# Kernel tuning notes

Measured on AMD Instinct MI355X. Metric: run time of the kernel, lower is better.

The kernel has to match this reference:

```python
import jax
import jax.numpy as jnp
from jax import lax

D_MODEL = 1024
BATCH = 2
SEQ = 8192
DEPTH = 1

GRID_W = 64
CTX_LEN = 256
N_DIR = 2
RET_HEADS = 4
RET_DK = 128
RET_DV = 128
RET_WIDTH = RET_HEADS * RET_DV
RET_CHUNK = 128
RWKV_HEADS = 8
RWKV_N = 64
RWKV_WIDTH = RWKV_HEADS * RWKV_N
DECAY_LORA = 32
AAA_LORA = 32
GATE_LORA = 96
D_FF = 2816
N_MOD = 9
ROPE_BASE = 10000.0
NORM_EPS = 1e-6
RET_GN_EPS = 1e-5
RWKV_GN_EPS = 64e-5
IN_SPLITS = (RET_WIDTH, 2 * RET_WIDTH, 3 * RET_WIDTH, 4 * RET_WIDTH,
             4 * RET_WIDTH + RWKV_WIDTH, 4 * RET_WIDTH + 2 * RWKV_WIDTH, 4 * RET_WIDTH + 3 * RWKV_WIDTH,
             4 * RET_WIDTH + 3 * RWKV_WIDTH + D_MODEL)
IN_WIDTH = 4 * RET_WIDTH + 3 * RWKV_WIDTH + 2 * D_MODEL


def rms_norm(x, g):
    xf = x.astype(jnp.float32)
    y = xf * lax.rsqrt(jnp.mean(xf * xf, axis=-1, keepdims=True) + NORM_EPS)
    return (y * g.astype(jnp.float32)).astype(x.dtype)


def modulate(t, shift, scale):
    return t * (1.0 + scale) + shift


def swiglu(t, w_gate, w_up, w_down):
    return (jax.nn.silu(t @ w_gate) * (t @ w_up)) @ w_down


def split_heads(t, n_heads):
    return t.reshape(t.shape[:-1] + (n_heads, t.shape[-1] // n_heads))


def head_norm(y, eps):
    mu = jnp.mean(y, axis=-1, keepdims=True)
    var = jnp.mean(jnp.square(y - mu), axis=-1, keepdims=True)
    return (y - mu) * lax.rsqrt(var + eps)


def centred_shift(z):
    zp = jnp.pad(z, ((0, 0), (1, 1), (0, 0)))
    return 0.5 * (zp[:, :-2] + zp[:, 2:])


def axial_rope(t, rows, cols):
    half = t.shape[-1] // 2
    n_freq = half // 2
    inv = ROPE_BASE ** (-jnp.arange(n_freq, dtype=jnp.float32) / n_freq)

    def rot(z, pos):
        ang = pos.astype(jnp.float32)[:, None] * inv[None, :]
        cos = jnp.cos(ang)[None, :, None, :]
        sin = jnp.sin(ang)[None, :, None, :]
        z1, z2 = z[..., :n_freq], z[..., n_freq:]
        return jnp.concatenate([z1 * cos - z2 * sin, z1 * sin + z2 * cos], axis=-1)

    return jnp.concatenate([rot(t[..., :half], rows), rot(t[..., half:], cols)], axis=-1)


def retention_chunks(q, k, v, log_gamma, state0):
    nd, bsz, length, nh, _ = q.shape
    n_chunks = length // RET_CHUNK
    idx = jnp.arange(RET_CHUNK)
    diff = idx[:, None] - idx[None, :]
    mask = diff[None] >= jnp.arange(nd)[:, None, None]
    lg = log_gamma[:, :, None, None]
    expo = jnp.where(mask[:, None], diff.astype(jnp.float32)[None, None], 0.0)
    intra = jnp.where(mask[:, None], jnp.exp(expo * lg), 0.0)
    idx_f = idx.astype(jnp.float32)
    dq = jnp.exp((idx_f + 1.0)[None, None, :] * log_gamma[:, :, None])
    dkk = jnp.exp((RET_CHUNK - 1.0 - idx_f)[None, None, :] * log_gamma[:, :, None])
    dq_t = jnp.swapaxes(dq, 1, 2)[:, None, :, :, None]
    dk_t = jnp.swapaxes(dkk, 1, 2)[:, None, :, :, None]
    dchunk = jnp.exp(RET_CHUNK * log_gamma)[:, None, :, None, None]

    def to_chunks(t):
        return jnp.moveaxis(t.reshape(nd, bsz, n_chunks, RET_CHUNK, nh, t.shape[-1]), 2, 0)

    def step(state, inp):
        qc, kc, vc = inp
        s = jnp.einsum('zbihd,zbjhd->zbhij', qc, kc) * intra[:, None]
        y = (jnp.einsum('zbhij,zbjhe->zbihe', s, vc)
             + jnp.einsum('zbihd,zbhde->zbihe', qc * dq_t, state))
        state = dchunk * state + jnp.einsum('zbjhd,zbjhe->zbhde', kc * dk_t, vc)
        return state, y

    state, ys = lax.scan(step, state0, (to_chunks(q), to_chunks(k), to_chunks(v)))
    y = jnp.moveaxis(ys, 0, 2).reshape(nd, bsz, length, nh, v.shape[-1])
    return y, state


def retention_segment(q, k, v, log_gamma, state0):
    both = lambda t: jnp.stack([t, jnp.flip(t, 1)])
    y, state = retention_chunks(both(q), both(k), both(v), log_gamma, state0)
    return y[0] + jnp.flip(y[1], 1), state


def retention_readout(y, g_raw):
    bsz, length = y.shape[:2]
    return jax.nn.silu(g_raw.astype(jnp.float32)) * head_norm(y, RET_GN_EPS).reshape(bsz, length, RET_WIDTH)


def rwkv_prepare(u, pr, pk, pv, mu_rkv, mu_x, w0, w1, w2, a0, a1, a2, k_k, k_a):
    f32 = jnp.float32
    u, pr, pk, pv = (t.astype(f32) for t in (u, pr, pk, pv))
    r = pr + mu_rkv[0] * (centred_shift(pr) - pr)
    k = pk + mu_rkv[1] * (centred_shift(pk) - pk)
    v = pv + mu_rkv[2] * (centred_shift(pv) - pv)
    du = centred_shift(u) - u
    xw = u + mu_x[0] * du
    xa = u + mu_x[1] * du
    xg = u + mu_x[2] * du
    w_pre = w0[:, None, None, :] + jnp.einsum('zblr,zrc->zblc', jnp.tanh(jnp.einsum('bld,zdr->zblr', xw, w1)), w2)
    decay = jnp.exp(-jnp.exp(-jax.nn.softplus(-w_pre) - 0.5))
    a = jax.nn.sigmoid(a0[:, None, None, :] + jnp.einsum('zblr,zrc->zblc', jnp.einsum('bld,zdr->zblr', xa, a1), a2))
    kk = split_heads(k * k_k, RWKV_HEADS)
    kk = (kk / jnp.maximum(jnp.sqrt(jnp.sum(kk * kk, axis=-1, keepdims=True)), 1e-12)).reshape(k.shape)
    k_eff = k[None] * (1.0 + (a - 1.0) * k_a)
    b_vec = kk[None] * a
    per_dir = lambda t: split_heads(jnp.stack([t[0], jnp.flip(t[1], 1)]), RWKV_HEADS)
    shared = lambda t: split_heads(jnp.stack([t, jnp.flip(t, 1)]), RWKV_HEADS)
    scan_in = (shared(r), per_dir(decay), per_dir(k_eff), shared(v), shared(-kk), per_dir(b_vec))
    return scan_in, r, k_eff[0], v, xg


def rwkv7_scan(r, w, k, v, a, b, state0):
    is_fwd = (jnp.arange(N_DIR) == 0)[:, None, None, None]

    def step(s, inp):
        rt, wt, kt, vt, at, bt = inp
        sa = jnp.einsum('zbhvk,zbhk->zbhv', s, at)
        s_new = s * wt[..., None, :] + sa[..., :, None] * bt[..., None, :] + vt[..., :, None] * kt[..., None, :]
        y = jnp.where(is_fwd, jnp.einsum('zbhvk,zbhk->zbhv', s_new, rt), jnp.einsum('zbhvk,zbhk->zbhv', s, rt))
        return s_new, y

    xs = tuple(jnp.moveaxis(t, 2, 0) for t in (r, w, k, v, a, b))
    state, ys = lax.scan(step, state0, xs)
    y = jnp.moveaxis(ys, 0, 2)
    return y[0] + jnp.flip(y[1], 1), state


def rwkv_readout(y, r, k, v, xg, g1, g2, r_k, ln_w, ln_b):
    bsz, length = y.shape[:2]
    yn = head_norm(y, RWKV_GN_EPS).reshape(bsz, length, RWKV_WIDTH) * ln_w + ln_b
    bonus = jnp.sum(split_heads(r * k, RWKV_HEADS) * r_k, axis=-1, keepdims=True) * split_heads(v, RWKV_HEADS)
    g = jax.nn.sigmoid(xg @ g1) @ g2
    return (yn + bonus.reshape(bsz, length, RWKV_WIDTH)) * g


def parallel_mixer(uc, ul, rows, cols, w_in, ret_decay_logit, w_ret_o, mu_rkv, mu_x, w0, w1, w2, a0, a1, a2,
                   g1, g2, k_k, k_a, r_k, ln_w, ln_b, w_rwkv_o, w_out, with_ctx_out):
    f32 = jnp.float32
    bsz = ul.shape[0]
    dt = ul.dtype
    c_q, c_k, c_v, c_g, c_r, c_rk, c_rv, c_gret, c_grw = jnp.split(uc @ w_in, IN_SPLITS, axis=-1)
    l_q, l_k, l_v, l_g, l_r, l_rk, l_rv, l_gret, l_grw = jnp.split(ul @ w_in, IN_SPLITS, axis=-1)

    log_gamma = jax.nn.log_sigmoid(ret_decay_logit.astype(f32))
    k_scale = RET_DK ** -0.5
    hd = lambda t: split_heads(t.astype(f32), RET_HEADS)
    ret_state0 = jnp.zeros((N_DIR, bsz, RET_HEADS, RET_DK, RET_DV), f32)
    y_ret_c, ret_state_c = retention_segment(hd(c_q), hd(c_k) * k_scale, hd(c_v), log_gamma, ret_state0)
    y_ret_l, _ = retention_segment(axial_rope(hd(l_q), rows, cols), axial_rope(hd(l_k), rows, cols) * k_scale,
                                   hd(l_v), log_gamma, ret_state_c)

    lora = (mu_rkv, mu_x, w0, w1, w2, a0, a1, a2, k_k, k_a)
    scan_c, r_c, k_c, v_c, xg_c = rwkv_prepare(uc, c_r, c_rk, c_rv, *lora)
    scan_l, r_l, k_l, v_l, xg_l = rwkv_prepare(ul, l_r, l_rk, l_rv, *lora)
    rw_state0 = jnp.zeros((N_DIR, bsz, RWKV_HEADS, RWKV_N, RWKV_N), f32)
    y_rw_c, rw_state_c = rwkv7_scan(*scan_c, rw_state0)
    y_rw_l, _ = rwkv7_scan(*scan_l, rw_state_c)

    def merge(y_ret, g_ret, y_rw, r, k, v, xg, gate_ret, gate_rw):
        ret_out = retention_readout(y_ret, g_ret).astype(dt) @ w_ret_o
        rw_out = rwkv_readout(y_rw, r, k, v, xg, g1, g2, r_k, ln_w, ln_b).astype(dt) @ w_rwkv_o
        return (jax.nn.sigmoid(gate_ret) * ret_out + jax.nn.sigmoid(gate_rw) * rw_out) @ w_out

    out_l = merge(y_ret_l, l_g, y_rw_l, r_l, k_l, v_l, xg_l, l_gret, l_grw)
    if with_ctx_out:
        return out_l, merge(y_ret_c, c_g, y_rw_c, r_c, k_c, v_c, xg_c, c_gret, c_grw)
    return out_l, None


def setup_inputs(seed: int = 0) -> dict:
    key = jax.random.key(seed)
    keys = iter(jax.random.split(key, 48))
    f32 = jnp.float32
    nrm = lambda shape, scale: scale * jax.random.normal(next(keys), shape, f32)
    uni = lambda shape, lo, hi: jax.random.uniform(next(keys), shape, f32, lo, hi)
    L, D = DEPTH, D_MODEL
    p = 2.0 ** (-5.0 - jnp.arange(RET_HEADS, dtype=f32))
    return {
        'x': nrm((BATCH, SEQ, D), 1.0),
        'c': nrm((BATCH, D), 1.0),
        'ctx': nrm((BATCH, CTX_LEN, D), 1.0),
        'c_ctx': nrm((D,), 1.0),
        'w_mod': nrm((L, D, N_MOD * D), 0.5 * D ** -0.5),
        'b_mod': nrm((L, N_MOD * D), 0.02),
        'g_ffn1': 1.0 + nrm((L, D), 0.02),
        'ffn1_w_gate': nrm((L, D, D_FF), D ** -0.5),
        'ffn1_w_up': nrm((L, D, D_FF), D ** -0.5),
        'ffn1_w_down': nrm((L, D_FF, D), D_FF ** -0.5),
        'g_mix': 1.0 + nrm((L, D), 0.02),
        'w_in': nrm((L, D, IN_WIDTH), D ** -0.5),
        'ret_decay_logit': jnp.log((1.0 - p) / p)[None, None, :] + nrm((L, N_DIR, RET_HEADS), 0.1),
        'w_ret_o': nrm((L, RET_WIDTH, D), RET_WIDTH ** -0.5),
        'rwkv_mu_rkv': uni((L, 3, RWKV_WIDTH), 0.0, 1.0),
        'rwkv_mu_x': uni((L, 3, D), 0.0, 1.0),
        'rwkv_w0': uni((L, N_DIR, RWKV_WIDTH), -6.0, 1.0),
        'rwkv_w1': nrm((L, N_DIR, D, DECAY_LORA), D ** -0.5),
        'rwkv_w2': nrm((L, N_DIR, DECAY_LORA, RWKV_WIDTH), 0.5 * DECAY_LORA ** -0.5),
        'rwkv_a0': nrm((L, N_DIR, RWKV_WIDTH), 0.5),
        'rwkv_a1': nrm((L, N_DIR, D, AAA_LORA), D ** -0.5),
# ... rest of the reference not shown
```

## Files before the change

kernel.hip:

```cpp
#include <hip/hip_runtime.h>
#include <hip/hip_cooperative_groups.h>
#include <cstdio>
#include <cstdint>
namespace cg = cooperative_groups;


namespace pg8 {
#define PG8_LAS __attribute__((address_space(3)))
typedef unsigned short bf16_t;
typedef short bf16x8 __attribute__((ext_vector_type(8)));
typedef float f32x4 __attribute__((ext_vector_type(4)));
typedef unsigned u32x4 __attribute__((ext_vector_type(4)));
constexpr int BM = 256, BK = 64, HALF = 128, HTB = HALF * BK * 2  , STAGE_BYTES = 8 * HTB, NXCD = 8, WGM = 8;

__host__ __device__ __forceinline__ int lds_byte(int r, int c) { const int st = (r >> 4) * 2 + (c >> 5), rr = r & 15, cc = c & 31, ob = rr * 64 + cc * 2; return st * 1024 + (ob ^ (((ob >> 9) & 1) << 5)); }
__host__ __device__ __forceinline__ void stage_rc(int b, int& R, int& C) { const int st = b / 1024, sb = b % 1024, swz = sb ^ (((sb >> 9) & 1) << 5); R = (st >> 1) * 16 + swz / 64; C = (st & 1) * 32 + (swz % 64) / 2; }
__host__ __device__ __forceinline__ int perm32(int rho) { const int n = rho >> 4, i = rho & 15; return 8 * (i >> 2) + 4 * n + (i & 3); }

struct Unit { int pm, pn; };
struct Gemm { const bf16_t* A; const bf16_t* Bt; int M, N, K, lda; };

struct StaticOrder {
    int nM, nN, nwg, G, c;
    __host__ __device__ void init(int M, int N, int G_, int c_) { nM = M / BM; nN = N / BM; nwg = nM * nN; G = G_; c = c_; }
// ... 649 lines not shown
    }
    }
    const int pp_start = seg * 256;
#pragma unroll 1
    for (int ci = 0; ci < 16; ++ci) {
        int lane_ = lane0; asm volatile("" : "+v"(lane_));
        const int lane = lane_, l15 = lane & 15, q = lane >> 4, hc = h * 64 + lane;
        const bf16x8* w2p = (const bf16x8*)(ws + WS_W2P) + (size_t)((Z * 8 + h) * 4) * 64 + lane; const bf16x8* a2p = (const bf16x8*)(ws + WS_A2P) + (size_t)((Z * 8 + h) * 4) * 64 + lane;
        const int R0 = rw_row(Z, b, pp_start + 16 * ci);
        {
            const int Rt = R0 + dir * l15;
            const float* hwp = HW + (size_t)Rt * 32 + 8 * q; const float* hap = HA + (size_t)Rt * 32 + 8 * q;
            const bf16x8 hwf = pack8(*(const f32x4*)hwp, *(const f32x4*)(hwp + 4)), haf = pack8(*(const f32x4*)hap, *(const f32x4*)(hap + 4));
#pragma unroll
            for (int ct = 0; ct < 4; ++ct) { const f32x4 z4 = {0.f, 0.f, 0.f, 0.f};
                const f32x4 d = MFMA16(hwf, w2p[64 * ct], z4), d2 = MFMA16(haf, a2p[64 * ct], z4);
                const float w0 = p.in[16][Z * 512 + h * 64 + 16 * ct + l15], a0 = p.in[19][Z * 512 + h * 64 + 16 * ct + l15];
                u32x2 w; w.x = cvtpk(-0.6065306597126334f * sigmoidf_(w0 + d[0]), -0.6065306597126334f * sigmoidf_(w0 + d[1]));
                w.y = cvtpk(-0.6065306597126334f * sigmoidf_(w0 + d[2]), -0.6065306597126334f * sigmoidf_(w0 + d[3]));
                *(LAS u32x2*)(LWB + (16 * ct + l15) * 32 + 8 * q) = w;
                w.x = cvtpk(sigmoidf_(a0 + d2[0]), sigmoidf_(a0 + d2[1])); w.y = cvtpk(sigmoidf_(a0 + d2[2]), sigmoidf_(a0 + d2[3]));
                *(LAS u32x2*)(LAB + (16 * ct + l15) * 32 + 8 * q) = w; }
        }
        const float invl = INVN[(size_t)(R0 + dir * l15) * 8 + h];
        const bool okp = Z ? has_next(R0) : has_prev(R0), okn = Z ? has_prev(R0 - 15) : has_next(R0 + 15);
        unsigned pkw[9], prw_[9], pvw[9];
#pragma unroll
        for (int m = 0; m < 9; ++m) { const bf16* r0 = prw + (size_t)(R0 + dir * (2 * m - 1)) * PLD + hc; const bf16* r1 = prw + (size_t)(R0 + dir * (2 * m)) * PLD + hc;
            const bool ok0 = m > 0 || okp, ok1 = m < 8 || okn;
            pkw[m] = (ok0 ? (unsigned)r0[512] : 0u) | ((ok1 ? (unsigned)r1[512] : 0u) << 16);
            if (MODE == 2) prw_[m] = (ok0 ? (unsigned)r0[0] : 0u) | ((ok1 ? (unsigned)r1[0] : 0u) << 16);
            pvw[m] = ident ? 0u : ((ok0 ? (unsigned)r0[1024] : 0u) | ((ok1 ? (unsigned)r1[1024] : 0u) << 16)); }
#define RWPOS(arr, j) (((j) & 1) ? bfhi(arr[(j) >> 1]) : bflo(arr[(j) >> 1]))
        asm volatile("" ::: "memory");
        unsigned lww[8], law[8];
        { const u32x4 a = *(const LAS u32x4*)(LWB + lane * 32), c = *(const LAS u32x4*)(LWB + lane * 32 + 16), d = *(const LAS u32x4*)(LAB + lane * 32), e = *(const LAS u32x4*)(LAB + lane * 32 + 16);
          lww[0] = a.x; lww[1] = a.y; lww[2] = a.z; lww[3] = a.w; lww[4] = c.x; lww[5] = c.y; lww[6] = c.z; lww[7] = c.w;
          law[0] = d.x; law[1] = d.y; law[2] = d.z; law[3] = d.w; law[4] = e.x; law[5] = e.y; law[6] = e.z; law[7] = e.w; }
        float cum = 0.f, Eprev = 1.f, Elast = 1.f;
        float ve = 0.f;
#pragma unroll
        for (int i = 0; i < 16; ++i) {
            const int idx = i + 1;
            const float lw = (i & 1) ? bfhi(lww[i >> 1]) : bflo(lww[i >> 1]); cum += lw;
            const float E = __expf(cum), Einv = __builtin_amdgcn_rcpf(E);
            const float asig = (i & 1) ? bfhi(law[i >> 1]) : bflo(law[i >> 1]);
            const float kc_ = RWPOS(pkw, idx); const float k = kc_ + mu_k * (0.5f * (RWPOS(pkw, idx - 1) + RWPOS(pkw, idx + 1)) - kc_);
            const float invn = __int_as_float(__builtin_amdgcn_readlane(__float_as_int(invl), i));
            const float kk = k * k_k * invn, keff = k * (1.0f + (asig - 1.0f) * k_a);
            const float at = -kk * Eprev, bh = kk * asig * Einv, kh = keff * Einv;
            const unsigned wab = cvtpk(at, bh);
            *(LAS unsigned short*)(IMG_A + i * 144 + lane * 2) = (unsigned short)(wab & 0xffffu); *(LAS unsigned short*)(IMG_B + i * 144 + lane * 2) = (unsigned short)(wab >> 16);
            float rt = 0.f;
            if (MODE == 2) { const float rc_ = RWPOS(prw_, idx); const float r = rc_ + mu_r * (0.5f * (RWPOS(prw_, idx - 1) + RWPOS(prw_, idx + 1)) - rc_); rt = r * (Z == 0 ? E : Eprev); }
            const unsigned wkr = cvtpk(kh, rt);
            *(LAS unsigned short*)(IMG_K + i * 144 + lane * 2) = (unsigned short)(wkr & 0xffffu); if (MODE == 2) *(LAS unsigned short*)(IMG_R + i * 144 + lane * 2) = (unsigned short)(wkr >> 16);
            float v = 0.f;
            { const float vc_ = RWPOS(pvw, idx); v = vc_ + mu_v * (0.5f * (RWPOS(pvw, idx - 1) + RWPOS(pvw, idx + 1)) - vc_);
                if (i & 1) *(LAS unsigned*)(VT + lane * 32 + 2 * (i - 1)) = cvtpk(ve, v); else ve = v; }
            Eprev = E; Elast = E;
        }
        asm volatile("" ::: "memory");
        bf16x8 fA[2], fB[2], fK[2], fR[2];
#pragma unroll
        for (int ks = 0; ks < 2; ++ks) { fA[ks] = ldperm(IMG_A, l15, q, ks); fB[ks] = ldperm(IMG_B, l15, q, ks); fK[ks] = ldperm(IMG_K, l15, q, ks); if (MODE == 2) fR[ks] = ldperm(IMG_R, l15, q, ks); }
        bf16x8 bkf[4];
        { const unsigned ta = (unsigned)(size_t)(q < 2 ? IMG_B : IMG_K) + (unsigned)((8 * (q & 1) + (l15 >> 2)) * 144 + 8 * (l15 & 3));
          u32x2 t0, t1, t2, t3, t4, t5, t6, t7;
          asm volatile("ds_read_b64_tr_b16 %0, %8\n\tds_read_b64_tr_b16 %1, %8 offset:576\n\tds_read_b64_tr_b16 %2, %8 offset:32\n\tds_read_b64_tr_b16 %3, %8 offset:608\n\t"
                       "ds_read_b64_tr_b16 %4, %8 offset:64\n\tds_read_b64_tr_b16 %5, %8 offset:640\n\tds_read_b64_tr_b16 %6, %8 offset:96\n\tds_read_b64_tr_b16 %7, %8 offset:672\n\ts_waitcnt lgkmcnt(0)"
                       : "=&v"(t0), "=&v"(t1), "=&v"(t2), "=&v"(t3), "=&v"(t4), "=&v"(t5), "=&v"(t6), "=&v"(t7) : "v"(ta) : "memory");
          bkf[0] = __builtin_bit_cast(bf16x8, (u32x4){t0.x, t0.y, t1.x, t1.y}); bkf[1] = __builtin_bit_cast(bf16x8, (u32x4){t2.x, t2.y, t3.x, t3.y});
          bkf[2] = __builtin_bit_cast(bf16x8, (u32x4){t4.x, t4.y, t5.x, t5.y}); bkf[3] = __builtin_bit_cast(bf16x8, (u32x4){t6.x, t6.y, t7.x, t7.y}); }
        asm volatile("" ::: "memory");
        {
            f32x4 gab = {0.f, 0.f, 0.f, 0.f}, gak = gab, grb = gab, grk = gab;
#pragma unroll
            for (int ks = 0; ks < 2; ++ks) { gab = MFMA16(fB[ks], fA[ks], gab); gak = MFMA16(fK[ks], fA[ks], gak); if (MODE == 2) { grb = MFMA16(fB[ks], fR[ks], grb); grk = MFMA16(fK[ks], fR[ks], grk); } }
#pragma unroll
            for (int r = 0; r < 4; ++r) { const int s = 4 * q + r; if (!(s < l15)) { gab[r] = 0.f; gak[r] = 0.f; } if (!(Z == 0 ? s <= l15 : s < l15)) { grb[r] = 0.f; grk[r] = 0.f; } }
            *(LAS f32x4*)(AAB + l15 * 64 + 16 * q) = gab; *(LAS f32x4*)(AAK + l15 * 64 + 16 * q) = gak;
            if (MODE == 2) { u32x2 w; w.x = cvtpk(grb[0], grb[1]); w.y = cvtpk(grb[2], grb[3]); *(LAS u32x2*)(A2 + l15 * 80 + 8 * q) = w;
                             w.x = cvtpk(grk[0], grk[1]); w.y = cvtpk(grk[2], grk[3]); *(LAS u32x2*)(A2 + l15 * 80 + 32 + 8 * q) = w; }
            *(LAS float*)(DV + lane * 4) = Elast;
        }
        f32x4 yp[4];
#pragma unroll
        for (int vt = 0; vt < 4; ++vt) { const bf16x8 sf0 = pack8(S[vt][0], S[vt][1]), sf1 = pack8(S[vt][2], S[vt][3]);
            f32x4 t1 = {0.f, 0.f, 0.f, 0.f}; t1 = MFMA16(fA[0], sf0, t1); t1 = MFMA16(fA[1], sf1, t1);
            *(LAS f32x4*)(T1 + (16 * vt + l15) * 64 + 16 * q) = t1;
            if (MODE == 2) { f32x4 y = {0.f, 0.f, 0.f, 0.f}; y = MFMA16(sf0, fR[0], y); y = MFMA16(sf1, fR[1], y); yp[vt] = y; } }
        asm volatile("" ::: "memory");
        float U[16]; unsigned vw_[8];
        { const u32x4 a = *(const LAS u32x4*)(VT + lane * 32), c = *(const LAS u32x4*)(VT + lane * 32 + 16); vw_[0] = a.x; vw_[1] = a.y; vw_[2] = a.z; vw_[3] = a.w; vw_[4] = c.x; vw_[5] = c.y; vw_[6] = c.z; vw_[7] = c.w; }
        { const f32x4 t0 = *(const LAS f32x4*)(T1 + lane * 64), t1 = *(const LAS f32x4*)(T1 + lane * 64 + 16), t2 = *(const LAS f32x4*)(T1 + lane * 64 + 32), t3 = *(const LAS f32x4*)(T1 + lane * 64 + 48);
#pragma unroll
          for (int r = 0; r < 4; ++r) { U[r] = t0[r]; U[4 + r] = t1[r]; U[8 + r] = t2[r]; U[12 + r] = t3[r]; } }
#pragma unroll
        for (int i = 1; i < 16; ++i) {
            float acc = U[i];
#pragma unroll
            for (int g = 0; g <= (i - 1) >> 2; ++g) { const f32x4 ab = *(const LAS f32x4*)(AAB + i * 64 + 16 * g);
#pragma unroll
                for (int r = 0; r < 4; ++r) if (4 * g + r < i) acc += ab[r] * U[4 * g + r];
                { const f32x4 ak = *(const LAS f32x4*)(AAK + i * 64 + 16 * g);
#pragma unroll
                    for (int r = 0; r < 4; ++r) if (4 * g + r < i) acc += ak[r] * ((r & 1) ? bfhi(vw_[(4 * g + r) >> 1]) : bflo(vw_[(4 * g + r) >> 1])); } }
            U[i] = acc;
        }
        { u32x4 w0_, w1_; w0_.x = cvtpk(U[0], U[1]); w0_.y = cvtpk(U[2], U[3]); w0_.z = cvtpk(U[4], U[5]); w0_.w = cvtpk(U[6], U[7]);
          w1_.x = cvtpk(U[8], U[9]); w1_.y = cvtpk(U[10], U[11]); w1_.z = cvtpk(U[12], U[13]); w1_.w = cvtpk(U[14], U[15]);
          *(LAS u32x4*)(UT + lane * 32) = w0_; *(LAS u32x4*)(UT + lane * 32 + 16) = w1_; }
        asm volatile("" ::: "memory");
        bf16x8 uvf[4];
#pragma unroll
        for (int t = 0; t < 4; ++t) uvf[t] = *(const LAS bf16x8*)((q < 2 ? UT : VT) + (16 * t + l15) * 32 + 16 * (q & 1));
        if (MODE == 2) {
            const bf16x8 a2f_ = *(const LAS bf16x8*)(A2 + l15 * 80 + 16 * q);
            const int Rt = R0 + dir * l15;
            bf16* yo = Z == 0 ? (bf16*)(ws + WS_PRW) + (size_t)Rt * PLD + RW_Y + h * 64 + 4 * q : (bf16*)(ws + WS_Y1) + (size_t)Rt * 512 + h * 64 + 4 * q;
#pragma unroll
            for (int vt = 0; vt < 4; ++vt) { const f32x4 y = MFMA16(uvf[vt], a2f_, yp[vt]);
                u32x2 w; w.x = cvtpk(y[0], y[1]); w.y = cvtpk(y[2], y[3]); *(u32x2*)(yo + 16 * vt) = w; }
        }
#pragma unroll
        for (int ct = 0; ct < 4; ++ct) { const f32x4 dv = *(const LAS f32x4*)(DV + (16 * ct + 4 * q) * 4);
#pragma unroll
            for (int vt = 0; vt < 4; ++vt) S[vt][ct] = MFMA16(bkf[ct], uvf[vt], S[vt][ct]) * dv; }
        asm volatile("s_waitcnt lgkmcnt(0)" ::: "memory");
    }
    const int l15 = lane0 & 15, q = lane0 >> 4;
    if (MODE == 0 && !ident) { float* o = (float*)(ws + WS_SEGQ) + ((size_t)scan * 32 + seg) * 4096 + l15 * 64 + 4 * q; asm volatile("" : "+v"(o));
#pragma unroll
        for (int vt = 0; vt < 4; ++vt)
#pragma unroll
            for (int ct = 0; ct < 4; ++ct) *(f32x4*)(o + (16 * vt) * 64 + 16 * ct) = S[vt][ct]; }
    if (MODE == 0 && ident) { float* o = segp_ptr(ws, scan, seg) + (4 * q) * 64 + l15;
        asm volatile("" : "+v"(o));
#pragma unroll
        for (int vt = 0; vt < 4; ++vt)
#pragma unroll
            for (int ct = 0; ct < 4; ++ct)
#pragma unroll
                for (int r = 0; r < 4; ++r) o[(16 * ct + r) * 64 + 16 * vt] = S[vt][ct][r]; }
}
__device__ __forceinline__ void rw_pass_a(const Params& p, LAS unsigned char* lds, int wave, int lane) {
    LAS unsigned char* wl = lds + wave * RW_WLDS;
#pragma unroll 1
    for (int it = blockIdx.x * NWAVES + wave; it < 1024 + 992; it += gridDim.x * NWAVES) {
        const bool ident = it >= 1024; const int t = it - 1024; const int scan = ident ? t / 31 : it >> 5, seg = ident ? 1 + t % 31 : it & 31;
        rw_segment<0>(p, wl, lane, scan, seg, ident);
    }
}
__device__ __forceinline__ void rw_pass_c(const Params& p, LAS unsigned char* lds, int wave, int lane) {
    LAS unsigned char* wl = lds + wave * RW_WLDS;
    if (wave < 4)
#pragma unroll 1
    for (int it = blockIdx.x * 4 + wave; it < 1024; it += gridDim.x * 4) rw_segment<2>(p, wl, lane, it >> 5, 1 + (it & 31), false);
}
__device__ __forceinline__ void rw_pass_b(const Params& p, int wave, int lane) {
    const int l15 = lane & 15, q = lane >> 4;
    for (int it = blockIdx.x * NWAVES + wave; it < 128; it += gridDim.x * NWAVES) {
        const int scan = it >> 2, vt = it & 3;
        float* qb = (float*)(p.ws + WS_SEGQ) + (size_t)scan * 32 * 4096 + (16 * vt + l15) * 64 + 4 * q;
        f32x4 S[4];
#pragma unroll
        for (int ct = 0; ct < 4; ++ct) S[ct] = *(const f32x4*)(qb + 16 * ct);
        f32x4 pa[4][2], pb[4][2];
#define RWB_LOADP(m_) do { const float* pt_ = segp_ptr(p.ws, scan, (m_)); _Pragma("unroll") for (int ct = 0; ct < 4; ++ct) _Pragma("unroll") for (int ks = 0; ks < 2; ++ks) { \
            const float* pr_ = pt_ + (16 * ct + l15) * 64 + 32 * ks + 4 * q; pa[ct][ks] = *(const f32x4*)pr_; pb[ct][ks] = *(const f32x4*)(pr_ + 16); } } while (0)
        RWB_LOADP(1);
#pragma unroll 1
        for (int m = 1; m < 32; ++m) {
            bf16x8 shi[2], slo[2];
#pragma unroll
            for (int ks = 0; ks < 2; ++ks) { const f32x4 a = S[2 * ks], bq = S[2 * ks + 1]; shi[ks] = pack8(a, bq);
                const u32x4 hw = __builtin_bit_cast(u32x4, shi[ks]);
                const f32x4 ah = {bflo(hw.x), bfhi(hw.x), bflo(hw.y), bfhi(hw.y)}, bh = {bflo(hw.z), bfhi(hw.z), bflo(hw.w), bfhi(hw.w)};
                slo[ks] = pack8(a - ah, bq - bh); }
            bf16x8 phi[4][2], plo[4][2];
#pragma unroll
            for (int ct = 0; ct < 4; ++ct)
#pragma unroll
                for (int ks = 0; ks < 2; ++ks) { const f32x4 a = pa[ct][ks], bq = pb[ct][ks]; phi[ct][ks] = pack8(a, bq); const u32x4 hw = __builtin_bit_cast(u32x4, phi[ct][ks]);
                    const f32x4 ah = {bflo(hw.x), bfhi(hw.x), bflo(hw.y), bfhi(hw.y)}, bh = {bflo(hw.z), bfhi(hw.z), bflo(hw.w), bfhi(hw.w)};
                    plo[ct][ks] = pack8(a - ah, bq - bh); }
            f32x4 N[4];
#pragma unroll
            for (int ct = 0; ct < 4; ++ct) N[ct] = *(const f32x4*)(qb + (size_t)m * 4096 + 16 * ct);
            if (m < 31) RWB_LOADP(m + 1);
#pragma unroll
            for (int ct = 0; ct < 4; ++ct) { f32x4 acc = N[ct];
#pragma unroll
                for (int ks = 0; ks < 2; ++ks) { acc = MFMA16(phi[ct][ks], shi[ks], acc); acc = MFMA16(plo[ct][ks], shi[ks], acc); acc = MFMA16(phi[ct][ks], slo[ks], acc); }
                N[ct] = acc; }
#pragma unroll
            for (int ct = 0; ct < 4; ++ct) { S[ct] = N[ct]; *(f32x4*)(qb + (size_t)m * 4096 + 16 * ct) = N[ct]; }
        }
#undef RWB_LOADP
    }
}
template <class F>
__device__ __forceinline__ void small_gemm(const bf16* A, int lda, const bf16* Bt, int K, int ntn, int ntiles, int wave, int lane, F f) {
    const int l15 = lane & 15, q = lane >> 4;
    for (int tile = blockIdx.x; tile < ntiles; tile += gridDim.x) {
        const int tm = tile / ntn, tn = tile % ntn, row0 = tm * 64 + 16 * (wave & 3), col0 = tn * 32 + 16 * (wave >> 2);
        const bf16* ap = A + (size_t)(row0 + l15) * lda + 8 * q; const bf16* bp = Bt + (size_t)(col0 + l15) * K + 8 * q;
        f32x4 acc0 = {0.f, 0.f, 0.f, 0.f}, acc1 = acc0;
#pragma unroll 4
        for (int ks = 0; ks < K / 32; ks += 2) { acc0 = MFMA16(ld8(bp + 32 * ks), ld8(ap + 32 * ks), acc0); acc1 = MFMA16(ld8(bp + 32 * ks + 32), ld8(ap + 32 * ks + 32), acc1); }
        f(row0 + l15, col0 + 4 * q, acc0 + acc1);
    }
}
struct CtxDownEpi { const float* xin; float* out; const float* gate; float sc;
    __device__ __forceinline__ void operator()(int row, int col, f32x4 acc) const { const size_t o = (size_t)row * DM + col; *(f32x4*)(out + o) = *(const f32x4*)(xin + o) + *(const f32x4*)(gate + col) * sc * acc; } };
__device__ __forceinline__ void p0_lora_frags(const Params& p) {
    for (int idx = blockIdx.x * NTHR + threadIdx.x; idx < 2 * 4096; idx += gridDim.x * NTHR) {
        const int which = idx >> 12, t = idx & 4095, lane = t & 63, ct = (t >> 6) & 3, h = (t >> 8) & 7, z = t >> 11, l15 = lane & 15, q = lane >> 4;
        const float* W = which ? p.in[21] : p.in[18]; float v[8];
#pragma unroll
        for (int e = 0; e < 8; ++e) v[e] = W[(size_t)(z * 32 + 8 * q + e) * 512 + h * 64 + 16 * ct + l15];
        u32x4 w; w.x = pk2(v[0], v[1]); w.y = pk2(v[2], v[3]); w.z = pk2(v[4], v[5]); w.w = pk2(v[6], v[7]);
        *(u32x4*)(p.ws + (which ? WS_A2P : WS_W2P) + (size_t)t * 16) = w;
    }
}

__device__ __forceinline__ void rwkv_readout(const Params& p, LAS unsigned char* lds, int wave, int lane) {
    LAS bf16* g2s = (LAS bf16*)lds; LAS bf16* a2s = g2s + 96 * 512;
    for (int i = threadIdx.x; i < 96 * 512; i += NTHR) g2s[i] = (bf16)f2bf(p.in[23][i]);
    for (int i = threadIdx.x; i < 32 * 512; i += NTHR) a2s[i] = (bf16)f2bf(p.in[21][i]);
    __syncthreads();
    bf16* prw = (bf16*)(p.ws + WS_PRW); const bf16* Y1 = (const bf16*)(p.ws + WS_Y1);
    const float* HA = (const float*)(p.ws + WS_HA); const float* HG = (const float*)(p.ws + WS_HG);
    const int gw = blockIdx.x * NWAVES + wave, NGW = gridDim.x * NWAVES;
    const int c0 = 8 * lane;
    float mur[8], muk[8], muv[8], kav[8], rkv[8], lnw[8], lnb[8], a0v[8];
#pragma unroll
    for (int e = 0; e < 8; ++e) { mur[e] = p.in[14][c0 + e]; muk[e] = p.in[14][512 + c0 + e]; muv[e] = p.in[14][1024 + c0 + e]; kav[e] = p.in[25][c0 + e]; rkv[e] = p.in[26][c0 + e];
        lnw[e] = p.in[27][c0 + e]; lnb[e] = p.in[28][c0 + e]; a0v[e] = p.in[19][c0 + e]; }
    for (int R = gw; R < ML; R += NGW) {
        bf16* row = prw + (size_t)R * PLD; const bool hp = has_prev(R), hn = has_next(R);
        float y[8], r[8], k[8], v[8];
        { const u32x4 a = *(const u32x4*)(row + RW_Y + c0), bb = *(const u32x4*)(Y1 + (size_t)R * 512 + c0); const unsigned aw[4] = {a.x, a.y, a.z, a.w}, bw[4] = {bb.x, bb.y, bb.z, bb.w};
#pragma unroll
          for (int e = 0; e < 4; ++e) { y[2 * e] = bflo(aw[e]) + bflo(bw[e]); y[2 * e + 1] = bfhi(aw[e]) + bfhi(bw[e]); } }
#pragma unroll
        for (int tns = 0; tns < 3; ++tns) {
            const u32x4 cc = *(const u32x4*)(row + 512 * tns + c0); u32x4 pp = {0u, 0u, 0u, 0u}, nn = {0u, 0u, 0u, 0u};
            if (hp) pp = *(const u32x4*)(row - PLD + 512 * tns + c0); if (hn) nn = *(const u32x4*)(row + PLD + 512 * tns + c0);
            const unsigned cw[4] = {cc.x, cc.y, cc.z, cc.w}, pw[4] = {pp.x, pp.y, pp.z, pp.w}, nw[4] = {nn.x, nn.y, nn.z, nn.w};
#pragma unroll
            for (int e = 0; e < 8; ++e) { const float cv = (e & 1) ? bfhi(cw[e >> 1]) : bflo(cw[e >> 1]), pv = (e & 1) ? bfhi(pw[e >> 1]) : bflo(pw[e >> 1]), nv = (e & 1) ? bfhi(nw[e >> 1]) : bflo(nw[e >> 1]);
                const float mu = tns == 0 ? mur[e] : (tns == 1 ? muk[e] : muv[e]); const float o = cv + mu * (0.5f * (pv + nv) - cv);
                if (tns == 0) r[e] = o; else if (tns == 1) k[e] = o; else v[e] = o; }
        }
        float s = 0.f;
#pragma unroll
        for (int e = 0; e < 8; ++e) s += y[e];
        const float mu = sum8(s) * (1.0f / 64.0f); float sq = 0.f;
#pragma unroll
        for (int e = 0; e < 8; ++e) { y[e] -= mu; sq += y[e] * y[e]; }
        const float rstd = 1.0f / sqrtf(sum8(sq) * (1.0f / 64.0f) + 64e-5f);
        float ap[8], g[8];
#pragma unroll
        for (int e = 0; e < 8; ++e) { ap[e] = a0v[e]; g[e] = 0.f; }
        const float hav = HA[(size_t)R * 32 + (lane & 31)];
#pragma unroll 4
        for (int j = 0; j < 32; ++j) { const float hv = __shfl(hav, j); const u32x4 w = *(const LAS u32x4*)(a2s + j * 512 + c0); const unsigned ww[4] = {w.x, w.y, w.z, w.w};
#pragma unroll
            for (int e = 0; e < 4; ++e) { ap[2 * e] += hv * bflo(ww[e]); ap[2 * e + 1] += hv * bfhi(ww[e]); } }
        const float hg0 = HG[(size_t)R * 96 + lane], hg1 = HG[(size_t)R * 96 + 64 + (lane & 31)];
#pragma unroll 4
        for (int j = 0; j < 96; ++j) { const float hv = j < 64 ? __shfl(hg0, j) : __shfl(hg1, j - 64); const u32x4 w = *(const LAS u32x4*)(g2s + j * 512 + c0); const unsigned ww[4] = {w.x, w.y, w.z, w.w};
#pragma unroll
            for (int e = 0; e < 4; ++e) { g[2 * e] += hv * bflo(ww[e]); g[2 * e + 1] += hv * bfhi(ww[e]); } }
        float bs = 0.f;
#pragma unroll
        for (int e = 0; e < 8; ++e) { const float asig = sigmoidf_(ap[e]); const float keff = k[e] * (1.0f + (asig - 1.0f) * kav[e]); bs += r[e] * keff * rkv[e]; }
        bs = sum8(bs);
        float o[8];
#pragma unroll
        for (int e = 0; e < 8; ++e) o[e] = (y[e] * rstd * lnw[e] + lnb[e] + bs * v[e]) * g[e];
        u32x4 w; w.x = pk2(o[0], o[1]); w.y = pk2(o[2], o[3]); w.z = pk2(o[4], o[5]); w.w = pk2(o[6], o[7]);
        *(u32x4*)(row + RW_Y + c0) = w;
    }
}

constexpr int LDS_BYTES = 147456 + 64;
constexpr int LDS_BARW = 147456;
constexpr int NPHASE = 17;
__global__ void __launch_bounds__(NTHR, 2) fwd_megakernel(Params p) {
    extern __shared__ __attribute__((aligned(16))) unsigned char lds_raw[];
    LAS unsigned char* lds = (LAS unsigned char*)lds_raw;
    cg::grid_group grid = cg::this_grid();
    const int tid = threadIdx.x, lane = tid & 63, wave = __builtin_amdgcn_readfirstlane(tid >> 6);
    unsigned char* ws = p.ws;
    const float* x = p.in[0]; const float* ctx = p.in[2];
    float* Hl = p.out; float* Hc = (float*)(ws + WS_HC);
    const float* modv = (const float*)(ws + WS_MODV);
    bf16* U = (bf16*)(ws + WS_U); bf16* ACT = (bf16*)(ws + WS_ACT); bf16* PRET = (bf16*)(ws + WS_PRET); bf16* PRW = (bf16*)(ws + WS_PRW);
    const int lo = p.ph_lo, hi = p.ph_hi, G = gridDim.x, bx = blockIdx.x;
#define IN(k) (lo <= (k) && (k) < hi)
#define SEAM(k) do { if (IN(k) && IN((k) + 1)) { xcd_barrier(bar); } } while (0)
    if (tid < 16) ((LAS unsigned*)(lds + LDS_BARW))[tid] = 0u;
    __syncthreads();
    if (p.ph_hi < 0) grid.sync();
    const XcdBarrier bar = xcd_barrier_post((unsigned*)(ws + WS_BAR), (volatile LAS unsigned*)(lds + LDS_BARW));

    if (IN(0)) { p0_modv(p, lds); p0_lora_frags(p); p0_weights(p, lds, wave, lane, 0, 18); } SEAM(0);
    if (IN(1)) norm_rows(x, ctx, p.in[6], modv, 0 * DM, 1 * DM, U, MT, wave, lane); SEAM(1);
    if (IN(2)) { pg8::Gemm g{U, (const bf16*)(ws + WS_GU1), MT, 2 * DFF, DM, DM}; pg8::StaticOrder S; S.init(MT, 2 * DFF, G, bx); EpiSwiGLU E{ACT, DFF};
        pg8::gemm_phase<EpiSwiGLU, pg8::StaticOrder, true, true>(lds, g, S, E); } SEAM(2);
    if (IN(3)) {
        small_gemm(ACT + (size_t)ML * DFF, DFF, (const bf16*)(ws + WS_D1), DFF, DM / 32, (MC / 64) * (DM / 32), wave, lane, CtxDownEpi{ctx, Hc, modv + 2 * NMODV + 2 * DM, 0.5f});
        pg8::Gemm g{ACT, (const bf16*)(ws + WS_D1), ML, DM, DFF, DFF}; pg8::StaticOrder S; S.init(ML, DM, G, bx); EpiResid E{x, ctx, Hl, Hc, modv, 2 * DM, 0.5f};
        pg8::gemm_phase<EpiResid, pg8::StaticOrder, false, true>(lds, g, S, E); } SEAM(3);
    if (IN(4)) norm_rows(Hl, Hc, p.in[10], modv, 3 * DM, 4 * DM, U, MT, wave, lane); SEAM(4);
    if (IN(5)) { pg8::Gemm g{U, (const bf16*)(ws + WS_WIN), MT, 4096, DM, DM}; pg8::StaticOrder S; S.init(MT, 4096, G, bx); EpiB<0, true> E{PRET, PRW, nullptr, PLD};
        pg8::gemm_phase<EpiB<0, true>, pg8::StaticOrder, true, true>(lds, g, S, E); } SEAM(5);
    if (IN(6)) p6_token_prep(p, wave, lane); SEAM(6);
    if (IN(7)) { rw_pass_a(p, lds, wave, lane); __syncthreads(); ret_kv_local(p, lds, wave, lane); } SEAM(7);
    if (IN(8)) { rw_pass_b(p, wave, lane); ret_scan(p); } SEAM(8);
    if (IN(9)) { rw_pass_c(p, lds, wave, lane); __syncthreads(); ret_out(p, lds, wave, lane, 0, G); } SEAM(9);
    if (IN(10)) { rwkv_readout(p, lds, wave, lane); norm_rows(Hl, Hc, p.in[10], modv, 3 * DM, 4 * DM, U, ML, wave, lane); __syncthreads(); p0_weights(p, lds, wave, lane, 18, NTRJOB); } SEAM(10);
    if (IN(11)) {
        pg8::StaticOrder S; S.init(ML, DM, G, bx);
        { pg8::Gemm g{PRET, (const bf16*)(ws + WS_RO), ML, DM, 512, PLD}; EpiB<0, false> E{PRET + 1024, nullptr, nullptr, PLD}; pg8::gemm_phase<EpiB<0, false>, pg8::StaticOrder, false, true>(lds, g, S, E); }
        { pg8::Gemm g{U, (const bf16*)(ws + WS_WG), ML, DM, DM, DM}; EpiB<1, false> E{PRET + 1024, nullptr, nullptr, PLD}; pg8::gemm_phase<EpiB<1, false>, pg8::StaticOrder, false, true>(lds, g, S, E); }
        { pg8::Gemm g{PRW + RW_Y, (const bf16*)(ws + WS_RWO), ML, DM, 512, PLD}; EpiB<0, false> E{PRW, nullptr, nullptr, PLD}; pg8::gemm_phase<EpiB<0, false>, pg8::StaticOrder, false, true>(lds, g, S, E); }
        { pg8::Gemm g{U, (const bf16*)(ws + WS_WG) + (size_t)DM * DM, ML, DM, DM, DM}; EpiB<2, false> E{PRET + 1024, nullptr, PRW, PLD}; pg8::gemm_phase<EpiB<2, false>, pg8::StaticOrder, false, true>(lds, g, S, E); }
    } SEAM(11);
    if (IN(12)) { pg8::Gemm g{PRET + 1024, (const bf16*)(ws + WS_WOUT), ML, DM, DM, PLD}; pg8::StaticOrder S; S.init(ML, DM, G, bx); EpiResid E{Hl, Hc, Hl, Hc, modv, 5 * DM, 1.0f};
        pg8::gemm_phase<EpiResid, pg8::StaticOrder, false, true>(lds, g, S, E); } SEAM(12);
    if (IN(13)) norm_rows(Hl, Hc, p.in[31], modv, 6 * DM, 7 * DM, U, ML, wave, lane); SEAM(13);
    if (IN(14)) { pg8::Gemm g{U, (const bf16*)(ws + WS_GU2), ML, 2 * DFF, DM, DM}; pg8::StaticOrder S; S.init(ML, 2 * DFF, G, bx); EpiSwiGLU E{ACT, DFF};
        pg8::gemm_phase<EpiSwiGLU, pg8::StaticOrder, true, true>(lds, g, S, E); } SEAM(14);
    if (IN(15)) { pg8::Gemm g{ACT, (const bf16*)(ws + WS_D2), ML, DM, DFF, DFF}; pg8::StaticOrder S; S.init(ML, DM, G, bx); EpiResid E{Hl, Hc, Hl, Hc, modv, 8 * DM, 0.5f};
        pg8::gemm_phase<EpiResid, pg8::StaticOrder, false, true>(lds, g, S, E); } SEAM(15);
    if (IN(16)) {
        const int gw = bx * NWAVES + wave, NGW = G * NWAVES; const float* gf = p.in[35];
        for (int R = gw; R < ML; R += NGW) { float* xr = Hl + (size_t)R * DM + 4 * lane; f32x4 v[4]; float s = 0.f;
#pragma unroll
            for (int j = 0; j < 4; ++j) { v[j] = *(const f32x4*)(xr + 256 * j); s += (v[j].x * v[j].x + v[j].y * v[j].y) + (v[j].z * v[j].z + v[j].w * v[j].w); }
            const float rstd = 1.0f / sqrtf(wave_sum(s) * (1.0f / DM) + 1e-6f);
#pragma unroll
            for (int j = 0; j < 4; ++j) *(f32x4*)(xr + 256 * j) = (v[j] * rstd) * *(const f32x4*)(gf + 4 * lane + 256 * j); }
    }
#undef IN
#undef SEAM
}

extern "C" void kernel_launch(void* const* d_in, const int* in_sizes, int n_in, void* d_out, int out_size, void* d_ws, size_t ws_size, hipStream_t stream) {
    static int grid = 0;
    if (grid == 0) {
        if (n_in != 36 || out_size != ML * DM || ws_size < 256 * MiB) { fprintf(stderr, "kernel_launch: unexpected problem (n_in %d out %d ws %zu)\n", n_in, out_size, ws_size); grid = -1; return; }
        int dev = 0, cus = 0, per_cu = 0;
        (void)hipGetDevice(&dev); (void)hipDeviceGetAttribute(&cus, hipDeviceAttributeMultiprocessorCount, dev);
        if (hipFuncSetAttribute((const void*)fwd_megakernel, hipFuncAttributeMaxDynamicSharedMemorySize, LDS_BYTES) != hipSuccess) { fprintf(stderr, "kernel_launch: hipFuncSetAttribute failed\n"); grid = -1; return; }
        if (hipOccupancyMaxActiveBlocksPerMultiprocessor(&per_cu, (const void*)fwd_megakernel, NTHR, LDS_BYTES) != hipSuccess || per_cu < 1) { fprintf(stderr, "kernel_launch: occupancy query says %d\n", per_cu); per_cu = 1; }
        (void)hipGetLastError();
        grid = cus * (per_cu > 1 ? 1 : per_cu);
        fprintf(stderr, "kernel_launch: cus %d per_cu %d grid %d\n", cus, per_cu, grid);
    }
    if (grid < 0) return;
    if (hipMemsetAsync((char*)d_ws + WS_BAR, 0, XCD_BAR_WORDS * 4, stream) != hipSuccess) { fprintf(stderr, "kernel_launch: memset of the barrier words failed\n"); return; }
    Params p{};
    for (int i = 0; i < 36; ++i) p.in[i] = (const float*)d_in[i];
    p.out = (float*)d_out; p.ws = (unsigned char*)d_ws; p.ph_lo = 0; p.ph_hi = NPHASE;
    void* args[] = {&p};
    hipError_t e = hipLaunchCooperativeKernel((const void*)fwd_megakernel, dim3(grid), dim3(NTHR), args, LDS_BYTES, stream);
    if (e != hipSuccess) fprintf(stderr, "kernel_launch: cooperative launch failed: %s (grid %d)\n", hipGetErrorString(e), grid);
}
```

Baseline: 1.847 ms.

## Use MFMA for RWKV readout LoRA and split phase 9 across block halves

The RWKV readout now computes its gate and a-LoRA projections with MFMA instructions on bf16 fragments that are packed once in phase 0, replacing the per-lane scalar FMA loops over LDS. Rows are processed in 16-row tiles by four waves per block. Phase 9 also changes: the chunk-state pass and the retention output run concurrently on disjoint halves of the blocks instead of back to back, and the chunk-state pass now uses all waves. The MFMA path reduces ALU work but leaves half the waves idle in the readout. Running each phase-9 task on half the blocks may leave one half waiting on the other.

```diff
diff --git a/kernel.hip b/kernel.hip
--- a/kernel.hip
+++ b/kernel.hip
@@ -825,11 +825,10 @@
         rw_segment<0>(p, wl, lane, scan, seg, ident);
     }
 }
-__device__ __forceinline__ void rw_pass_c(const Params& p, LAS unsigned char* lds, int wave, int lane) {
+__device__ __forceinline__ void rw_pass_c(const Params& p, LAS unsigned char* lds, int wave, int lane, int nblk) {
     LAS unsigned char* wl = lds + wave * RW_WLDS;
-    if (wave < 4)
 #pragma unroll 1
-    for (int it = blockIdx.x * 4 + wave; it < 1024; it += gridDim.x * 4) rw_segment<2>(p, wl, lane, it >> 5, 1 + (it & 31), false);
+    for (int it = blockIdx.x * NWAVES + wave; it < 1024; it += nblk * NWAVES) rw_segment<2>(p, wl, lane, it >> 5, 1 + (it & 31), false);
 }
 __device__ __forceinline__ void rw_pass_b(const Params& p, int wave, int lane) {
     const int l15 = lane & 15, q = lane >> 4;
@@ -898,64 +897,71 @@
     }
 }
 
+constexpr size_t WS_G2P = 8 * MiB, WS_A2P0 = 8 * MiB + 96 * 1024;
+__device__ __forceinline__ void p0_g2_frags(const Params& p) {
+    for (int idx = blockIdx.x * NTHR + threadIdx.x; idx < 6144 + 2048; idx += gridDim.x * NTHR) {
+        const bool isa = idx >= 6144; const int t = isa ? idx - 6144 : idx, lane = t & 63, l15 = lane & 15, q = lane >> 4;
+        const int ct = isa ? t >> 6 : (t >> 6) / 3, ks = isa ? 0 : (t >> 6) % 3;
+        const float* W = isa ? p.in[21] : p.in[23]; float v[8];
+#pragma unroll
+        for (int e = 0; e < 8; ++e) v[e] = W[(size_t)(32 * ks + 8 * q + e) * 512 + 16 * ct + l15];
+        u32x4 w; w.x = pk2(v[0], v[1]); w.y = pk2(v[2], v[3]); w.z = pk2(v[4], v[5]); w.w = pk2(v[6], v[7]);
+        *(u32x4*)(p.ws + (isa ? WS_A2P0 : WS_G2P) + (size_t)t * 16) = w;
+    }
+}
 __device__ __forceinline__ void rwkv_readout(const Params& p, LAS unsigned char* lds, int wave, int lane) {
-    LAS bf16* g2s = (LAS bf16*)lds; LAS bf16* a2s = g2s + 96 * 512;
-    for (int i = threadIdx.x; i < 96 * 512; i += NTHR) g2s[i] = (bf16)f2bf(p.in[23][i]);
-    for (int i = threadIdx.x; i < 32 * 512; i += NTHR) a2s[i] = (bf16)f2bf(p.in[21][i]);
+    LAS bf16x8* g2s = (LAS bf16x8*)lds; LAS bf16x8* a2s = g2s + 6144;
+    { const u32x4* src = (const u32x4*)(p.ws + WS_G2P); LAS u32x4* dst = (LAS u32x4*)lds;
+      for (int i = threadIdx.x; i < 8192; i += NTHR) dst[i] = src[i]; }
     __syncthreads();
     bf16* prw = (bf16*)(p.ws + WS_PRW); const bf16* Y1 = (const bf16*)(p.ws + WS_Y1);
     const float* HA = (const float*)(p.ws + WS_HA); const float* HG = (const float*)(p.ws + WS_HG);
-    const int gw = blockIdx.x * NWAVES + wave, NGW = gridDim.x * NWAVES;
-    const int c0 = 8 * lane;
-    float mur[8], muk[8], muv[8], kav[8], rkv[8], lnw[8], lnb[8], a0v[8];
-#pragma unroll
-    for (int e = 0; e < 8; ++e) { mur[e] = p.in[14][c0 + e]; muk[e] = p.in[14][512 + c0 + e]; muv[e] = p.in[14][1024 + c0 + e]; kav[e] = p.in[25][c0 + e]; rkv[e] = p.in[26][c0 + e];
-        lnw[e] = p.in[27][c0 + e]; lnb[e] = p.in[28][c0 + e]; a0v[e] = p.in[19][c0 + e]; }
-    for (int R = gw; R < ML; R += NGW) {
-        bf16* row = prw + (size_t)R * PLD; const bool hp = has_prev(R), hn = has_next(R);
-        float y[8], r[8], k[8], v[8];
-        { const u32x4 a = *(const u32x4*)(row + RW_Y + c0), bb = *(const u32x4*)(Y1 + (size_t)R * 512 + c0); const unsigned aw[4] = {a.x, a.y, a.z, a.w}, bw[4] = {bb.x, bb.y, bb.z, bb.w};
-#pragma unroll
-          for (int e = 0; e < 4; ++e) { y[2 * e] = bflo(aw[e]) + bflo(bw[e]); y[2 * e + 1] = bfhi(aw[e]) + bfhi(bw[e]); } }
-#pragma unroll
-        for (int tns = 0; tns < 3; ++tns) {
-            const u32x4 cc = *(const u32x4*)(row + 512 * tns + c0); u32x4 pp = {0u, 0u, 0u, 0u}, nn = {0u, 0u, 0u, 0u};
-            if (hp) pp = *(const u32x4*)(row - PLD + 512 * tns + c0); if (hn) nn = *(const u32x4*)(row + PLD + 512 * tns + c0);
-            const unsigned cw[4] = {cc.x, cc.y, cc.z, cc.w}, pw[4] = {pp.x, pp.y, pp.z, pp.w}, nw[4] = {nn.x, nn.y, nn.z, nn.w};
-#pragma unroll
-            for (int e = 0; e < 8; ++e) { const float cv = (e & 1) ? bfhi(cw[e >> 1]) : bflo(cw[e >> 1]), pv = (e & 1) ? bfhi(pw[e >> 1]) : bflo(pw[e >> 1]), nv = (e & 1) ? bfhi(nw[e >> 1]) : bflo(nw[e >> 1]);
-                const float mu = tns == 0 ? mur[e] : (tns == 1 ? muk[e] : muv[e]); const float o = cv + mu * (0.5f * (pv + nv) - cv);
-                if (tns == 0) r[e] = o; else if (tns == 1) k[e] = o; else v[e] = o; }
-        }
-        float s = 0.f;
-#pragma unroll
-        for (int e = 0; e < 8; ++e) s += y[e];
-        const float mu = sum8(s) * (1.0f / 64.0f); float sq = 0.f;
-#pragma unroll
-        for (int e = 0; e < 8; ++e) { y[e] -= mu; sq += y[e] * y[e]; }
-        const float rstd = 1.0f / sqrtf(sum8(sq) * (1.0f / 64.0f) + 64e-5f);
-        float ap[8], g[8];
-#pragma unroll
-        for (int e = 0; e < 8; ++e) { ap[e] = a0v[e]; g[e] = 0.f; }
-        const float hav = HA[(size_t)R * 32 + (lane & 31)];
-#pragma unroll 4
-        for (int j = 0; j < 32; ++j) { const float hv = __shfl(hav, j); const u32x4 w = *(const LAS u32x4*)(a2s + j * 512 + c0); const unsigned ww[4] = {w.x, w.y, w.z, w.w};
-#pragma unroll
-            for (int e = 0; e < 4; ++e) { ap[2 * e] += hv * bflo(ww[e]); ap[2 * e + 1] += hv * bfhi(ww[e]); } }
-        const float hg0 = HG[(size_t)R * 96 + lane], hg1 = HG[(size_t)R * 96 + 64 + (lane & 31)];
-#pragma unroll 4
-        for (int j = 0; j < 96; ++j) { const float hv = j < 64 ? __shfl(hg0, j) : __shfl(hg1, j - 64); const u32x4 w = *(const LAS u32x4*)(g2s + j * 512 + c0); const unsigned ww[4] = {w.x, w.y, w.z, w.w};
-#pragma unroll
-            for (int e = 0; e < 4; ++e) { g[2 * e] += hv * bflo(ww[e]); g[2 * e + 1] += hv * bfhi(ww[e]); } }
-        float bs = 0.f;
-#pragma unroll
-        for (int e = 0; e < 8; ++e) { const float asig = sigmoidf_(ap[e]); const float keff = k[e] * (1.0f + (asig - 1.0f) * kav[e]); bs += r[e] * keff * rkv[e]; }
-        bs = sum8(bs);
-        float o[8];
-#pragma unroll
-        for (int e = 0; e < 8; ++e) o[e] = (y[e] * rstd * lnw[e] + lnb[e] + bs * v[e]) * g[e];
-        u32x4 w; w.x = pk2(o[0], o[1]); w.y = pk2(o[2], o[3]); w.z = pk2(o[4], o[5]); w.w = pk2(o[6], o[7]);
-        *(u32x4*)(row + RW_Y + c0) = w;
+    const int l15 = lane & 15, q = lane >> 4;
+    if (wave < 4)
+#pragma unroll 1
+    for (int it = blockIdx.x * 4 + wave; it < ML / 16; it += gridDim.x * 4) {
+        const int R = 16 * it + l15; const bool hp = has_prev(R), hn = has_next(R);
+        bf16x8 hgf[3];
+#pragma unroll
+        for (int ks = 0; ks < 3; ++ks) { const float* hp_ = HG + (size_t)R * 96 + 32 * ks + 8 * q; hgf[ks] = pack8(*(const f32x4*)hp_, *(const f32x4*)(hp_ + 4)); }
+        const float* hap = HA + (size_t)R * 32 + 8 * q; const bf16x8 haf = pack8(*(const f32x4*)hap, *(const f32x4*)(hap + 4));
+        bf16* row = prw + (size_t)R * PLD;
+#pragma unroll 1
+        for (int h = 0; h < 8; ++h) {
+            f32x4 g[4], ap[4], yv[4], rv[4], kv[4], vv[4];
+#pragma unroll
+            for (int t = 0; t < 4; ++t) { const int ct = 4 * h + t; f32x4 a = {0.f, 0.f, 0.f, 0.f};
+#pragma unroll
+                for (int ks = 0; ks < 3; ++ks) a = MFMA16(g2s[(ct * 3 + ks) * 64 + lane], hgf[ks], a);
+                g[t] = a; const f32x4 z4 = {0.f, 0.f, 0.f, 0.f}; ap[t] = MFMA16(a2s[ct * 64 + lane], haf, z4); }
+            float s = 0.f;
+#pragma unroll
+            for (int t = 0; t < 4; ++t) { const int c0 = h * 64 + 16 * t + 4 * q;
+                const u32x2 ya = *(const u32x2*)(row + RW_Y + c0), yb = *(const u32x2*)(Y1 + (size_t)R * 512 + c0);
+                yv[t] = (f32x4){bflo(ya.x) + bflo(yb.x), bfhi(ya.x) + bfhi(yb.x), bflo(ya.y) + bflo(yb.y), bfhi(ya.y) + bfhi(yb.y)};
+                s += (yv[t][0] + yv[t][1]) + (yv[t][2] + yv[t][3]);
+#pragma unroll
+                for (int tns = 0; tns < 3; ++tns) {
+                    const u32x2 cc = *(const u32x2*)(row + 512 * tns + c0); u32x2 pp = {0u, 0u}, nn = {0u, 0u};
+                    if (hp) pp = *(const u32x2*)(row - PLD + 512 * tns + c0); if (hn) nn = *(const u32x2*)(row + PLD + 512 * tns + c0);
+                    const f32x4 cv = {bflo(cc.x), bfhi(cc.x), bflo(cc.y), bfhi(cc.y)}, pv = {bflo(pp.x), bfhi(pp.x), bflo(pp.y), bfhi(pp.y)}, nv = {bflo(nn.x), bfhi(nn.x), bflo(nn.y), bfhi(nn.y)};
+                    const f32x4 mu = *(const f32x4*)(p.in[14] + 512 * tns + c0); const f32x4 o = cv + mu * ((pv + nv) * 0.5f - cv);
+                    if (tns == 0) rv[t] = o; else if (tns == 1) kv[t] = o; else vv[t] = o; }
+            }
+            s += __shfl_xor(s, 16); s += __shfl_xor(s, 32);
+            const float mu = s * (1.0f / 64.0f); float sq = 0.f, bs = 0.f;
+#pragma unroll
+            for (int t = 0; t < 4; ++t) { const int c0 = h * 64 + 16 * t + 4 * q; yv[t] = yv[t] - mu; sq += (yv[t][0] * yv[t][0] + yv[t][1] * yv[t][1]) + (yv[t][2] * yv[t][2] + yv[t][3] * yv[t][3]);
+                const f32x4 a0 = *(const f32x4*)(p.in[19] + c0), ka = *(const f32x4*)(p.in[25] + c0), rk = *(const f32x4*)(p.in[26] + c0);
+#pragma unroll
+                for (int r = 0; r < 4; ++r) { const float asig = sigmoidf_(a0[r] + ap[t][r]); bs += rv[t][r] * (kv[t][r] * (1.0f + (asig - 1.0f) * ka[r])) * rk[r]; } }
+            sq += __shfl_xor(sq, 16); sq += __shfl_xor(sq, 32); bs += __shfl_xor(bs, 16); bs += __shfl_xor(bs, 32);
+            const float rstd = 1.0f / sqrtf(sq * (1.0f / 64.0f) + 64e-5f);
+#pragma unroll
+            for (int t = 0; t < 4; ++t) { const int c0 = h * 64 + 16 * t + 4 * q; const f32x4 lw = *(const f32x4*)(p.in[27] + c0), lb = *(const f32x4*)(p.in[28] + c0);
+                const f32x4 o = (yv[t] * rstd * lw + lb + vv[t] * bs) * g[t];
+                u32x2 w; w.x = cvtpk(o[0], o[1]); w.y = cvtpk(o[2], o[3]); *(u32x2*)(row + RW_Y + c0) = w; }
+        }
     }
 }
 
@@ -980,7 +986,7 @@
     if (p.ph_hi < 0) grid.sync();
     const XcdBarrier bar = xcd_barrier_post((unsigned*)(ws + WS_BAR), (volatile LAS unsigned*)(lds + LDS_BARW));
 
-    if (IN(0)) { p0_modv(p, lds); p0_lora_frags(p); p0_weights(p, lds, wave, lane, 0, 18); } SEAM(0);
+    if (IN(0)) { p0_modv(p, lds); p0_lora_frags(p); p0_g2_frags(p); p0_weights(p, lds, wave, lane, 0, 18); } SEAM(0);
     if (IN(1)) norm_rows(x, ctx, p.in[6], modv, 0 * DM, 1 * DM, U, MT, wave, lane); SEAM(1);
     if (IN(2)) { pg8::Gemm g{U, (const bf16*)(ws + WS_GU1), MT, 2 * DFF, DM, DM}; pg8::StaticOrder S; S.init(MT, 2 * DFF, G, bx); EpiSwiGLU E{ACT, DFF};
         pg8::gemm_phase<EpiSwiGLU, pg8::StaticOrder, true, true>(lds, g, S, E); } SEAM(2);
@@ -994,7 +1000,7 @@
     if (IN(6)) p6_token_prep(p, wave, lane); SEAM(6);
     if (IN(7)) { rw_pass_a(p, lds, wave, lane); __syncthreads(); ret_kv_local(p, lds, wave, lane); } SEAM(7);
     if (IN(8)) { rw_pass_b(p, wave, lane); ret_scan(p); } SEAM(8);
-    if (IN(9)) { rw_pass_c(p, lds, wave, lane); __syncthreads(); ret_out(p, lds, wave, lane, 0, G); } SEAM(9);
+    if (IN(9)) { const int nc = G / 2; if (bx < nc) rw_pass_c(p, lds, wave, lane, nc); else ret_out(p, lds, wave, lane, nc, G - nc); } SEAM(9);
     if (IN(10)) { rwkv_readout(p, lds, wave, lane); norm_rows(Hl, Hc, p.in[10], modv, 3 * DM, 4 * DM, U, ML, wave, lane); __syncthreads(); p0_weights(p, lds, wave, lane, 18, NTRJOB); } SEAM(10);
     if (IN(11)) {
         pg8::StaticOrder S; S.init(ML, DM, G, bx);
```

New measurement: 1.777 ms. 1.04x faster.
